# Kernel optimization log

Measured on AMD Instinct MI355X. Metric: run time of the kernel, lower is better.

Reference implementation:

```python
"""Hybrid decoder layer with parallel head groups (Hymba-style integration).

One layer (DEPTH = 1) over the residual stream x: (BATCH, SEQ, D_MODEL) float32.
  h   = RMSNorm(x)
  P   = h @ w_in            single combined input projection, columns partitioned into
        [NSA q | NSA k/v for compressed, selected, window branches | NSA branch gates | gMLP u,v]
  A   = native sparse attention head group (16 query heads, 4 KV groups, ALiBi, QK-norm)
  Bm  = chunked gMLP spatial-gating head group (8 channel groups, causal 128x128 mixing per group)
  x   = x + concat(A, Bm) @ w_out
  x   = x + ConvFFN(RMSNorm(x))   gated MLP with causal depthwise conv (width 3) before the activation
Output: (BATCH, SEQ, D_MODEL).
"""
import numpy as np
import jax
import jax.numpy as jnp
from jax import lax

D_MODEL = 2048
BATCH = 4
SEQ = 4096
DEPTH = 1

D_MIX = D_MODEL
NSA_HEADS = 16
NSA_KV_GROUPS = 4
NSA_REP = NSA_HEADS // NSA_KV_GROUPS
HEAD_DIM = 64
NSA_WIDTH = NSA_HEADS * HEAD_DIM
GMLP_WIDTH = D_MIX - NSA_WIDTH
GMLP_GROUPS = 8
GMLP_GROUP_DIM = GMLP_WIDTH // GMLP_GROUPS
GMLP_CHUNK = 128
CMP_BLOCK = 32
CMP_STRIDE = 16
CMP_HIDDEN = 256
SEL_BLOCK = 64
SEL_TOPK = 16
WINDOW = 512
Q_BLOCK = 128
N_BRANCH = 3
Q_COLS = NSA_WIDTH
KV_COLS = NSA_KV_GROUPS * HEAD_DIM
GATE_COLS = NSA_HEADS * N_BRANCH
IN_COLS = Q_COLS + 6 * KV_COLS + GATE_COLS + 2 * GMLP_WIDTH
D_FF = 5632
CONV_WIDTH = 3
NORM_EPS = 1e-6
LN_EPS = 1e-5
NEG_BIG = -1e30
SEL_BIG = 1e9


def _rms_norm(x, w):
    xf = x.astype(jnp.float32)
    y = xf * lax.rsqrt(jnp.mean(xf * xf, axis=-1, keepdims=True) + NORM_EPS)
    return (y * w.astype(jnp.float32)).astype(x.dtype)


def _layer_norm(x, w, b):
    xf = x.astype(jnp.float32)
    mu = jnp.mean(xf, axis=-1, keepdims=True)
    var = jnp.mean(jnp.square(xf - mu), axis=-1, keepdims=True)
    y = (xf - mu) * lax.rsqrt(var + LN_EPS)
    return (y * w.astype(jnp.float32) + b.astype(jnp.float32)).astype(x.dtype)


def _masked_softmax(s, mask):
    s = jnp.where(mask, s, NEG_BIG)
    m = jnp.max(s, axis=-1, keepdims=True)
    e = jnp.where(mask, jnp.exp(s - m), 0.0)
    return e / jnp.maximum(jnp.sum(e, axis=-1, keepdims=True), 1e-30)


def _alibi_slopes(n):
    return np.power(2.0, -8.0 * np.arange(1, n + 1) / n).astype(np.float32)


def _cmp_sel_overlap(n_cmp, n_sel):
    start = np.arange(n_cmp)[:, None] * CMP_STRIDE
    s0 = np.arange(n_sel)[None, :] * SEL_BLOCK
    return ((start < s0 + SEL_BLOCK) & (start + CMP_BLOCK > s0)).astype(np.float32)


def _compress(raw, idx, pos, w1, w2):
    blk = raw[:, idx] + pos[None, None, :, None, :]
    b, n, l, g, d = blk.shape
    blk = blk.transpose(0, 3, 1, 2, 4).reshape(b, g, n, l * d)
    return jax.nn.gelu(blk @ w1) @ w2


def _nsa(q, kc_raw, vc_raw, ks, vs, kw, vw, gate_logits, q_norm_w, k_norm_w, cmp_pos, cmp_w1, cmp_w2):
    B, T, _ = q.shape
    G, R, Dh = NSA_KV_GROUPS, NSA_REP, HEAD_DIM
    n_cmp = (T - CMP_BLOCK) // CMP_STRIDE + 1
    n_sel = T // SEL_BLOCK
    k_sel = min(SEL_TOPK, n_sel)
    n_qb = T // Q_BLOCK

    q = _rms_norm(q.reshape(B, T, NSA_HEADS, Dh), q_norm_w) * (Dh ** -0.5)
    q = q.reshape(B, T, G, R, Dh).transpose(0, 2, 3, 1, 4)
    gates = jax.nn.sigmoid(gate_logits.astype(jnp.float32))
    gates = gates.reshape(B, T, G, R, N_BRANCH).transpose(0, 2, 3, 1, 4)

    def kv_heads(a):
        return a.reshape(B, T, G, Dh)

    idx_c = np.arange(n_cmp)[:, None] * CMP_STRIDE + np.arange(CMP_BLOCK)[None, :]
    kc = _rms_norm(_compress(kv_heads(kc_raw), idx_c, cmp_pos[0], cmp_w1[0], cmp_w2[0]), k_norm_w[0])
    vc = _compress(kv_heads(vc_raw), idx_c, cmp_pos[1], cmp_w1[1], cmp_w2[1])
    cmp_end = jnp.asarray(idx_c[:, -1].astype(np.int32))
    cmp_center = jnp.asarray(idx_c.mean(axis=1).astype(np.float32))
    overlap = jnp.asarray(_cmp_sel_overlap(n_cmp, n_sel))

    ks = _rms_norm(kv_heads(ks), k_norm_w[1]).transpose(0, 2, 1, 3).reshape(B, G, n_sel, SEL_BLOCK, Dh)
    vs = kv_heads(vs).transpose(0, 2, 1, 3).reshape(B, G, n_sel, SEL_BLOCK, Dh)

    pad = ((0, 0), (0, 0), (WINDOW, 0), (0, 0))
    kw = jnp.pad(_rms_norm(kv_heads(kw), k_norm_w[2]).transpose(0, 2, 1, 3), pad)
    vw = jnp.pad(kv_heads(vw).transpose(0, 2, 1, 3), pad)

    slopes = jnp.asarray(_alibi_slopes(NSA_HEADS).reshape(G, R))[None, :, :, None, None]
    b_idx = jnp.arange(B)[:, None, None, None]
    g_idx = jnp.arange(G)[None, :, None, None]
    sel_off = jnp.arange(SEL_BLOCK, dtype=jnp.int32)
    win_off = jnp.arange(WINDOW + Q_BLOCK, dtype=jnp.int32)
    blk_ids = jnp.arange(n_sel, dtype=jnp.int32)

    def attend_block(qb):
        q0 = qb * Q_BLOCK
        qblk = lax.dynamic_slice_in_dim(q, q0, Q_BLOCK, axis=3)
        gblk = lax.dynamic_slice_in_dim(gates, q0, Q_BLOCK, axis=3)
        t = q0 + jnp.arange(Q_BLOCK, dtype=jnp.int32)
        tf = t.astype(jnp.float32)

        s_c = jnp.einsum('bgrqd,bgnd->bgrqn', qblk, kc).astype(jnp.float32)
        s_c = s_c - slopes * (tf[:, None] - cmp_center[None, :])
        p_c = _masked_softmax(s_c, cmp_end[None, :] <= t[:, None])
        o_c = jnp.einsum('bgrqn,bgnd->bgrqd', p_c.astype(vc.dtype), vc)

        imp = jnp.einsum('bgrqn,nj->bgqj', p_c, overlap)
        cur = t[:, None] // SEL_BLOCK
        valid = blk_ids[None, :] <= cur
        forced = (blk_ids[None, :] == 0) | (blk_ids[None, :] == cur) | (blk_ids[None, :] == cur - 1)
        score = jnp.where(valid, jnp.where(forced, SEL_BIG, imp), -SEL_BIG)
        top_val, top_idx = lax.top_k(score, k_sel)
        kg = ks[b_idx, g_idx, top_idx]
        vg = vs[b_idx, g_idx, top_idx]
        pos = top_idx[..., None] * SEL_BLOCK + sel_off
        m_s = (top_val > -0.5 * SEL_BIG)[..., None] & (pos <= t[:, None, None])
        s_s = jnp.einsum('bgrqd,bgqkld->bgrqkl', qblk, kg).astype(jnp.float32)
        s_s = s_s - slopes[..., None] * (tf[:, None, None] - pos.astype(jnp.float32))[:, :, None]
        n_keys = k_sel * SEL_BLOCK
        p_s = _masked_softmax(s_s.reshape(B, G, R, Q_BLOCK, n_keys),
                              m_s.reshape(B, G, 1, Q_BLOCK, n_keys)).reshape(s_s.shape)
        o_s = jnp.einsum('bgrqkl,bgqkld->bgrqd', p_s.astype(vg.dtype), vg)

        kwb = lax.dynamic_slice_in_dim(kw, q0, WINDOW + Q_BLOCK, axis=2)
        vwb = lax.dynamic_slice_in_dim(vw, q0, WINDOW + Q_BLOCK, axis=2)
        posw = q0 - WINDOW + win_off
        dist = t[:, None] - posw[None, :]
        m_w = (posw[None, :] >= 0) & (dist >= 0) & (dist < WINDOW)
        s_w = jnp.einsum('bgrqd,bgkd->bgrqk', qblk, kwb).astype(jnp.float32)
        s_w = s_w - slopes * dist.astype(jnp.float32)
        p_w = _masked_softmax(s_w, m_w)
        o_w = jnp.einsum('bgrqk,bgkd->bgrqd', p_w.astype(vwb.dtype), vwb)

        o = gblk[..., 0:1] * o_c + gblk[..., 1:2] * o_s + gblk[..., 2:3] * o_w
        return o.astype(q.dtype)

    out = lax.map(attend_block, jnp.arange(n_qb, dtype=jnp.int32))
    return out.transpose(1, 0, 4, 2, 3, 5).reshape(B, T, NSA_WIDTH)


def _spatial_gating(z, ln_w, ln_b, sw, sb):
    B, T, _ = z.shape
    u, v = jnp.split(jax.nn.gelu(z), 2, axis=-1)
    v = _layer_norm(v, ln_w, ln_b)
    v = v.reshape(B, T // GMLP_CHUNK, GMLP_CHUNK, GMLP_GROUPS, GMLP_GROUP_DIM)
    causal = jnp.tril(jnp.ones((GMLP_CHUNK, GMLP_CHUNK), dtype=bool))
    w = jnp.where(causal[None], sw, jnp.zeros_like(sw))
    v_mix = jnp.einsum('gts,bnsgc->bntgc', w, v) + sb.T[None, None, :, :, None]
    return u * v_mix.reshape(B, T, GMLP_WIDTH)


def _conv_ffn(x, w_up, conv_w, conv_b, w_down):
    h = x @ w_up
    T = h.shape[1]
    hp = jnp.pad(h, ((0, 0), (CONV_WIDTH - 1, 0), (0, 0)))
    h = conv_b + sum(conv_w[k] * hp[:, k:k + T] for k in range(CONV_WIDTH))
    gate, up = jnp.split(h, 2, axis=-1)
    return (jax.nn.silu(gate) * up) @ w_down


def setup_inputs(seed: int = 0) -> dict:
    key = jax.random.key(seed)
    ks = jax.random.split(key, 18)
    f32 = jnp.float32
    nrm = lambda k, shape, s: jax.random.normal(k, shape, f32) * s
    return {
        "x": nrm(ks[0], (BATCH, SEQ, D_MODEL), 1.0),
        "attn_norm_w": 1.0 + nrm(ks[1], (D_MODEL,), 0.02),
        "w_in": nrm(ks[2], (D_MODEL, IN_COLS), D_MODEL ** -0.5),
        "q_norm_w": 1.0 + nrm(ks[3], (HEAD_DIM,), 0.02),
        "k_norm_w": 1.0 + nrm(ks[4], (N_BRANCH, HEAD_DIM), 0.02),
        "cmp_pos": nrm(ks[5], (2, CMP_BLOCK, HEAD_DIM), 0.1),
        "cmp_w1": nrm(ks[6], (2, CMP_BLOCK * HEAD_DIM, CMP_HIDDEN), (CMP_BLOCK * HEAD_DIM) ** -0.5),
        "cmp_w2": nrm(ks[7], (2, CMP_HIDDEN, HEAD_DIM), CMP_HIDDEN ** -0.5),
        "gmlp_ln_w": 1.0 + nrm(ks[8], (GMLP_WIDTH,), 0.02),
        "gmlp_ln_b": nrm(ks[9], (GMLP_WIDTH,), 0.02),
        "spatial_w": nrm(ks[10], (GMLP_GROUPS, GMLP_CHUNK, GMLP_CHUNK), 0.5 * GMLP_CHUNK ** -0.5),
        "spatial_b": 1.0 + nrm(ks[11], (GMLP_GROUPS, GMLP_CHUNK), 0.1),
        "w_out": nrm(ks[12], (D_MIX, D_MODEL), D_MIX ** -0.5),
        "ffn_norm_w": 1.0 + nrm(ks[13], (D_MODEL,), 0.02),
        "w_up": nrm(ks[14], (D_MODEL, 2 * D_FF), D_MODEL ** -0.5),
        "conv_w": nrm(ks[15], (CONV_WIDTH, 2 * D_FF), CONV_WIDTH ** -0.5),
        "conv_b": nrm(ks[16], (2 * D_FF,), 0.02),
        "w_down": nrm(ks[17], (D_FF, D_MODEL), D_FF ** -0.5),
    }


def reference(x, attn_norm_w, w_in, q_norm_w, k_norm_w, cmp_pos, cmp_w1, cmp_w2, gmlp_ln_w, gmlp_ln_b,
              spatial_w, spatial_b, w_out, ffn_norm_w, w_up, conv_w, conv_b, w_down):
    splits = [int(c) for c in np.cumsum([Q_COLS] + [KV_COLS] * 6 + [GATE_COLS])]
    for _ in range(DEPTH):
        h = _rms_norm(x, attn_norm_w)
        proj = h @ w_in
        q, kc, vc, ksl, vsl, kwn, vwn, gl, z = jnp.split(proj, splits, axis=-1)
        a = _nsa(q, kc, vc, ksl, vsl, kwn, vwn, gl, q_norm_w, k_norm_w, cmp_pos, cmp_w1, cmp_w2)
        b = _spatial_gating(z, gmlp_ln_w, gmlp_ln_b, spatial_w, spatial_b)
        x = x + jnp.concatenate([a, b], axis=-1) @ w_out
        x = x + _conv_ffn(_rms_norm(x, ffn_norm_w), w_up, conv_w, conv_b, w_down)
    return x
```

## Files before the change

kernel.hip:

```cpp
#include <hip/hip_runtime.h>
#include <cstdio>
#include <cstdint>

constexpr int D_MODEL = 2048, BATCH = 4, SEQ = 4096, MTOK = BATCH * SEQ;
constexpr int IN_COLS = 4656, NPROJ = 4864;
constexpr int D_FF = 5632, N_UP = 2 * D_FF;
constexpr int NBG = 16;
constexpr size_t KVSZ = (size_t)NBG * SEQ * 64;
constexpr float LOG2E = 1.4426950408889634f;

constexpr size_t MiB = 1u << 20;
constexpr size_t WS_CTL = 0;
constexpr size_t WS_WIN = 1 * MiB, WS_WOUT = 20 * MiB, WS_WUP = 28 * MiB, WS_WDOWN = 72 * MiB, WS_W1C = 94 * MiB;
constexpr size_t WS_SMALL = 96 * MiB;
constexpr size_t SM_BIASP = 0, SM_BIAS1 = 65536, SM_R2 = 131072, SM_W2T = 196608  , SM_SWB = 262144  ;
constexpr size_t WS_XN = 97 * MiB;
constexpr size_t WS_Q = 161 * MiB;
constexpr size_t WS_KV6 = 193 * MiB;
constexpr size_t WS_U = 241 * MiB, WS_GV = 273 * MiB;
constexpr size_t WS_GATES = 305 * MiB;
constexpr size_t WS_VSTAT = 308 * MiB;
constexpr size_t WS_KC = 310 * MiB, WS_VC = 310 * MiB + 524288;
constexpr size_t WS_HC = 311 * MiB;
constexpr size_t WS_AB = 315 * MiB;
// ... 376 lines not shown
            PG8_LDA(At, 1, 1); PG8_STAGE(PG8_SA(1, 0), a3, voffA);
            PG8_BAR; PG8_WAIT_L(0); PG8_MMA(1, 0, At, B0); PG8_BAR; PG8_SCHED;
            PG8_STAGE(PG8_SB(1, 1), b3 + hstepB, voffB);
            PG8_WAIT_V(6); PG8_BAR; PG8_MMA(1, 1, At, B1); PG8_BAR;
            }
        }
        if constexpr (ALIGN_EPI) { if (wr == 0) PG8_BAR; }
        if constexpr (!Epi::AFTER_DRAIN) { E(acc, cur, wr, wc, fr, fq); S.done(cur); }
        if (!has_next) break;
#pragma unroll
        for (int a = 0; a < 2; ++a)
#pragma unroll
            for (int b = 0; b < 2; ++b)
#pragma unroll
                for (int m = 0; m < 4; ++m)
#pragma unroll
                    for (int n = 0; n < 2; ++n) acc[a][b][m][n] = (f32x4){0.f, 0.f, 0.f, 0.f};
        cur = nxt; cA = nA; cB = nB; ++ui;
        if constexpr (ALIGN_EPI) { if (wr == 1) PG8_BAR; }
    }
    PG8_WAIT_V(0);
    if constexpr (!ALIGN_EPI) { if (wr == 0) PG8_BAR; }
    PG8_BAR;
    if constexpr (Epi::AFTER_DRAIN) { E.fused(acc, cur, wr, wc, fr, fq, lds, wid, lane); S.done(cur); }
#undef PG8_SA
#undef PG8_SB
#undef PG8_STAGE
#undef PG8_LDA
#undef PG8_LDB
#undef PG8_MMA
#undef PG8_WAIT_V
#undef PG8_WAIT_L
#undef PG8_BAR
#undef PG8_SCHED
}
}
constexpr int NWAVES = 8;
template <class RowMap>
__device__ __forceinline__ void transpose_item(const float* __restrict__ W, int K, int N, bf16_t* WT, const float* __restrict__ kscale, RowMap rm, LAS float* scr, int item, int lane) {
    const int nblk = (N + 31) / 32, kb = item / nblk, nb = item % nblk, k0 = 64 * kb, n0 = 32 * nb;
    const int nr = n0 + (lane & 31);
    float v[32];
#pragma unroll
    for (int i = 0; i < 32; ++i) { const int kk = 2 * i + (lane >> 5); v[i] = (nr < N) ? W[(size_t)(k0 + kk) * N + nr] : 0.f; }
    if (kscale) {
#pragma unroll
        for (int i = 0; i < 32; ++i) v[i] *= kscale[k0 + 2 * i + (lane >> 5)];
    }
#pragma unroll
    for (int i = 0; i < 32; ++i) scr[(2 * i + (lane >> 5)) * 33 + (lane & 31)] = v[i];
    asm volatile("s_waitcnt lgkmcnt(0)" ::: "memory");
    const int c = lane & 7;
#pragma unroll
    for (int j = 0; j < 4; ++j) { const int nl = (lane >> 3) + 8 * j, n = n0 + nl;
        if (n < N) { const LAS float* s = scr + (8 * c) * 33 + nl;
            u32x4_t o; o.x = pk2(s[0 * 33], s[1 * 33]); o.y = pk2(s[2 * 33], s[3 * 33]); o.z = pk2(s[4 * 33], s[5 * 33]); o.w = pk2(s[6 * 33], s[7 * 33]);
            *(u32x4_t*)(WT + (size_t)rm(n) * K + k0 + 8 * c) = o; } }
    asm volatile("s_waitcnt lgkmcnt(0)" ::: "memory");
}
struct RmIdent { __device__ __forceinline__ int operator()(int n) const { return n; } };
struct RmWin {
    __device__ __forceinline__ int operator()(int c) const {
        const int nc = c < 2560 ? c : (c < 2608 ? 4608 + (c - 2560) : 2560 + (c - 2608));
        const int tile = nc >> 8, L = nc & 255, wc = L >> 6, bj = (L >> 5) & 1, j = L & 31;
        return tile * 256 + 128 * bj + 32 * wc + j;
    }
};
struct RmWup {
    __device__ __forceinline__ int operator()(int c) const { const int up = c >= D_FF, cc = up ? c - D_FF : c; return (cc >> 7) * 256 + up * 128 + (cc & 127); }
};

struct Ptrs {
    const float* in[18]; float* out; unsigned char* ws;
};

__device__ __forceinline__ void p0_prologue(const Ptrs& P, LAS unsigned char* lds, int vcu, int G, const int wave) {
    const int lane = fresh_lane();
    LAS float* scr = (LAS float*)(lds + wave * 16384);
    const int gw = vcu * NWAVES + wave, NGW = G * NWAVES;
    unsigned char* ws = P.ws;
    bf16_t* WinT = (bf16_t*)(ws + WS_WIN); bf16_t* WoutT = (bf16_t*)(ws + WS_WOUT); bf16_t* WupT = (bf16_t*)(ws + WS_WUP); bf16_t* WdownT = (bf16_t*)(ws + WS_WDOWN); bf16_t* W1cT = (bf16_t*)(ws + WS_W1C);
    const float* x = P.in[0]; const float* attn_norm_w = P.in[1]; const float* w_in = P.in[2]; const float* cmp_pos = P.in[5]; const float* cmp_w1 = P.in[6];
    const float* w_out = P.in[12]; const float* ffn_norm_w = P.in[13]; const float* w_up = P.in[14]; const float* w_down = P.in[17];
    constexpr int I_IN = 32 * 146, I_OUT = 32 * 64, I_UP = 32 * 352, I_DOWN = 88 * 64, I_W1 = 32 * 8, I_W2 = 4 * 2;
    constexpr int NITEMS = I_IN + I_OUT + I_UP + I_DOWN + 2 * I_W1 + 2 * I_W2;
    for (int it = gw; it < NITEMS; it += NGW) {
        int r = it;
        if (r < I_IN) { transpose_item(w_in, 2048, IN_COLS, WinT, nullptr, RmWin(), scr, r, lane); continue; } r -= I_IN;
        if (r < I_OUT) { transpose_item(w_out, 2048, 2048, WoutT, nullptr, RmIdent(), scr, r, lane); continue; } r -= I_OUT;
        if (r < I_UP) { transpose_item(w_up, 2048, N_UP, WupT, ffn_norm_w, RmWup(), scr, r, lane); continue; } r -= I_UP;
        if (r < I_DOWN) { transpose_item(w_down, D_FF, 2048, WdownT, nullptr, RmIdent(), scr, r, lane); continue; } r -= I_DOWN;
        if (r < I_W1) { transpose_item(cmp_w1, 2048, 256, W1cT, nullptr, RmIdent(), scr, r, lane); continue; } r -= I_W1;
        if (r < I_W1) { transpose_item(cmp_w1 + (size_t)2048 * 256, 2048, 256, W1cT + (size_t)256 * 2048, nullptr, RmIdent(), scr, r, lane); continue; } r -= I_W1;
        { const int kv = r >= I_W2 ? 1 : 0; transpose_item(P.in[7] + (size_t)kv * 256 * 64, 256, 64, (bf16_t*)(ws + WS_SMALL + SM_W2T) + (size_t)kv * 64 * 256, nullptr, RmIdent(), scr, r - kv * I_W2, lane); }
    }
    for (int i = gw * 64 + lane; i < 8 * 16384; i += NGW * 64) { const int t = (i >> 7) & 127, sx = i & 127; ((bf16_t*)(ws + WS_SMALL + SM_SWB))[i] = (bf16_t)(sx <= t ? f2bf(P.in[10][i]) : 0u); }
    for (int p = gw; p < 256; p += NGW) {
        const int L = 64 * ((p >> 5) & 3) + 32 * (p >> 7) + (p & 31);
        if (L >= 48) { u32x4_t z = {0u, 0u, 0u, 0u}; u32x4_t* d = (u32x4_t*)(WinT + (size_t)(18 * 256 + p) * 2048);
#pragma unroll
            for (int j = 0; j < 4; ++j) d[lane + 64 * j] = z; }
    }
    bf16_t* XN = (bf16_t*)(ws + WS_XN);
    for (int m = gw; m < MTOK; m += 2 * NGW) {
        const int m2 = m + NGW;
        const f32x4_t* xr = (const f32x4_t*)(x + (size_t)m * D_MODEL) + lane;
        const f32x4_t* xr2 = (const f32x4_t*)(x + (size_t)(m2 < MTOK ? m2 : m) * D_MODEL) + lane;
        f32x4_t v[8], v2[8]; float s = 0.f, s2 = 0.f;
#pragma unroll
        for (int j = 0; j < 8; ++j) { v[j] = xr[64 * j]; v2[j] = xr2[64 * j]; }
#pragma unroll
        for (int j = 0; j < 8; ++j) { s += (v[j][0] * v[j][0] + v[j][1] * v[j][1]) + (v[j][2] * v[j][2] + v[j][3] * v[j][3]); s2 += (v2[j][0] * v2[j][0] + v2[j][1] * v2[j][1]) + (v2[j][2] * v2[j][2] + v2[j][3] * v2[j][3]); }
        const float r = __builtin_amdgcn_rsqf(wave_sum(s) * (1.0f / D_MODEL) + 1e-6f), r2 = __builtin_amdgcn_rsqf(wave_sum(s2) * (1.0f / D_MODEL) + 1e-6f);
        u32x2_t* o8 = (u32x2_t*)(XN + (size_t)m * D_MODEL) + lane; u32x2_t* o82 = (u32x2_t*)(XN + (size_t)m2 * D_MODEL) + lane;
#pragma unroll
        for (int j = 0; j < 8; ++j) { const f32x4_t w = ((const f32x4_t*)attn_norm_w)[lane + 64 * j];
            u32x2_t o; o.x = pk2(v[j][0] * r * w[0], v[j][1] * r * w[1]); o.y = pk2(v[j][2] * r * w[2], v[j][3] * r * w[3]); o8[64 * j] = o;
            if (m2 < MTOK) { u32x2_t q; q.x = pk2(v2[j][0] * r2 * w[0], v2[j][1] * r2 * w[1]); q.y = pk2(v2[j][2] * r2 * w[2], v2[j][3] * r2 * w[3]); o82[64 * j] = q; } }
    }
    float* BIASP = (float*)(ws + WS_SMALL + SM_BIASP);
    for (int it = gw; it < 64; it += NGW) {
        const int kv = it >> 5, kc = it & 31; f32x4_t a = {0.f, 0.f, 0.f, 0.f};
        const float* pp = cmp_pos + kv * 2048 + kc * 64; const float* w1 = cmp_w1 + ((size_t)kv * 2048 + kc * 64) * 256;
        for (int k = 0; k < 64; ++k) { const f32x4_t w = ((const f32x4_t*)(w1 + (size_t)k * 256))[lane]; a += w * pp[k]; }
        ((f32x4_t*)(BIASP + (size_t)it * 256))[lane] = a;
    }
}

__device__ __forceinline__ void bias1_stage(unsigned char* ws, int idx  ) {
    const float* BIASP = (const float*)(ws + WS_SMALL + SM_BIASP); float* BIAS1 = (float*)(ws + WS_SMALL + SM_BIAS1);
    const int kv = idx >> 8, j = idx & 255; float s = 0.f;
    for (int kc = 0; kc < 32; ++kc) s += BIASP[(size_t)(kv * 32 + kc) * 256 + j];
    BIAS1[idx] = s;
}
__device__ __forceinline__ void cmp2_row(const Ptrs& P, int R, int lane) {
    unsigned char* ws = P.ws; const bf16_t* HC = (const bf16_t*)(ws + WS_HC);
    const int kv = R >> 12, rr = R & 4095, n = rr & 255;
    bf16_t* dst = (bf16_t*)(ws + (kv ? WS_VC : WS_KC)) + (size_t)rr * 64 + lane;
    if (n == 255) { *dst = 0; return; }
    const float* w2 = P.in[7] + (size_t)kv * 256 * 64;
    const u32x2_t hr = *(const u32x2_t*)(HC + (size_t)R * 256 + 4 * lane);
    float h[4] = {__uint_as_float(hr.x << 16), __uint_as_float(hr.x & 0xffff0000u), __uint_as_float(hr.y << 16), __uint_as_float(hr.y & 0xffff0000u)};
    float o = 0.f;
    for (int jj = 0; jj < 64; ++jj) {
#pragma unroll
        for (int i = 0; i < 4; ++i) o += __shfl(h[i], jj) * w2[(size_t)(4 * jj + i) * 64 + lane];
    }
    if (kv == 0) { const float ss = wave_sum(o * o); o *= __builtin_amdgcn_rsqf(ss * (1.0f / 64.0f) + 1e-6f) * P.in[4][lane]; }
    *dst = (bf16_t)f2bf(o);
}

__device__ __forceinline__ void gmlp_unit_v1(const Ptrs& P, LAS unsigned char* lds, int unit, const int wave_s) {
    unsigned char* ws = P.ws; const int tid = fresh_tid(wave_s);
    const int g = unit & 7, chunk = (unit >> 3) & 31, b = unit >> 8; const int m0 = b * SEQ + chunk * 128;
    LAS float* vn = (LAS float*)lds; LAS float* Wl = (LAS float*)(lds + 65536); LAS float* st = (LAS float*)(lds + 131072);
    const bf16_t* GV = (const bf16_t*)(ws + WS_GV); const bf16_t* U = (const bf16_t*)(ws + WS_U); const float* VSTAT = (const float*)(ws + WS_VSTAT);
    bf16_t* AB = (bf16_t*)(ws + WS_AB);
    const float* ln_w = P.in[8]; const float* ln_b = P.in[9]; const float* sw = P.in[10]; const float* sb = P.in[11];
    if (tid < 128) { const float* p = VSTAT + (size_t)(m0 + tid) * 32; float s1 = 0.f, s2 = 0.f;
#pragma unroll
        for (int i = 0; i < 16; ++i) { s1 += p[2 * i]; s2 += p[2 * i + 1]; }
        const float mean = s1 * (1.0f / 1024.0f); float var = s2 * (1.0f / 1024.0f) - mean * mean; var = var < 0.f ? 0.f : var;
        st[2 * tid] = mean; st[2 * tid + 1] = __builtin_amdgcn_rsqf(var + 1e-5f); }
    for (int i = 0; i < 32; ++i) { const int idx = tid + 512 * i, t = idx >> 7, s = idx & 127; Wl[idx] = (s <= t) ? sw[(size_t)g * 16384 + idx] : 0.f; }
    __syncthreads();
#pragma unroll
    for (int i = 0; i < 4; ++i) { const int idx = tid + 512 * i, s = idx >> 4, c8 = idx & 15;
        const u32x4_t raw = *(const u32x4_t*)(GV + (size_t)(m0 + s) * 1024 + g * 128 + 8 * c8); float f[8]; unpack8(raw, f);
        const float mean = st[2 * s], rstd = st[2 * s + 1];
#pragma unroll
        for (int e = 0; e < 8; ++e) { const int c = g * 128 + 8 * c8 + e; vn[s * 128 + 8 * c8 + e] = (f[e] - mean) * rstd * ln_w[c] + ln_b[c]; } }
    __syncthreads();
    const int c = tid & 127, tq = tid >> 7;
    for (int i = 0; i < 8; ++i) {
        const int t0 = 4 * (tq + 4 * i); float a0 = 0.f, a1 = 0.f, a2 = 0.f, a3 = 0.f;
        for (int s4 = 0; s4 <= t0; s4 += 4) {
            const f32x4_t w0 = *(const LAS f32x4_t*)(Wl + (t0 + 0) * 128 + s4), w1 = *(const LAS f32x4_t*)(Wl + (t0 + 1) * 128 + s4), w2 = *(const LAS f32x4_t*)(Wl + (t0 + 2) * 128 + s4), w3 = *(const LAS f32x4_t*)(Wl + (t0 + 3) * 128 + s4);
#pragma unroll
            for (int k = 0; k < 4; ++k) { const float v = vn[(s4 + k) * 128 + c]; a0 += w0[k] * v; a1 += w1[k] * v; a2 += w2[k] * v; a3 += w3[k] * v; }
        }
        const float av[4] = {a0, a1, a2, a3};
#pragma unroll
        for (int k = 0; k < 4; ++k) { const int t = t0 + k; const size_t row = (size_t)(m0 + t);
            const float uu = bf2f(U[row * 1024 + g * 128 + c]); AB[row * 2048 + 1024 + g * 128 + c] = (bf16_t)f2bf(uu * (av[k] + sb[g * 128 + t])); }
    }
    __syncthreads();
}

__device__ __forceinline__ void conv_item(const Ptrs& P, int b, int idx) {
    const int t = idx / 704, c8 = idx % 704, c0 = 8 * c8, j = c0 >> 7, i0 = c0 & 127;
    const bf16_t* HID = (const bf16_t*)(P.ws + WS_HID); const float* cw = P.in[15]; const float* cb = P.in[16];
    float gt[8], up[8];
#pragma unroll
    for (int e = 0; e < 8; ++e) { gt[e] = cb[c0 + e]; up[e] = cb[D_FF + c0 + e]; }
#pragma unroll
    for (int k = 0; k < 3; ++k) { const int tt = t - 2 + k; if (tt < 0) continue;
        float hg[8], hu[8]; unpack8(*(const u32x4_t*)(HID + (size_t)tt * N_UP + 256 * j + i0), hg); unpack8(*(const u32x4_t*)(HID + (size_t)tt * N_UP + 256 * j + 128 + i0), hu);
#pragma unroll
        for (int e = 0; e < 8; ++e) { gt[e] += cw[(size_t)k * N_UP + c0 + e] * hg[e]; up[e] += cw[(size_t)k * N_UP + D_FF + c0 + e] * hu[e]; } }
    float r[8];
#pragma unroll
    for (int e = 0; e < 8; ++e) r[e] = gt[e] * sigmoidf_(gt[e]) * up[e];
    u32x4_t o; o.x = pk2(r[0], r[1]); o.y = pk2(r[2], r[3]); o.z = pk2(r[4], r[5]); o.w = pk2(r[6], r[7]);
    *(u32x4_t*)((bf16_t*)(P.ws + WS_G) + ((size_t)b * SEQ + t) * D_FF + c0) = o;
}

namespace nsa {
using bf16x8 = __attribute__((ext_vector_type(8))) short;
using s16x4 = __attribute__((ext_vector_type(4))) short;
using f32x16 = __attribute__((ext_vector_type(16))) float;
typedef float f32x2_t __attribute__((ext_vector_type(2))); typedef __bf16 bf16x2_t __attribute__((ext_vector_type(2)));
constexpr int L_K = 0, L_V = 16384, L_WSF = 32768, L_OST = 34816, L_IMP = 100352, L_MASK = 116736, L_WU = 117248, L_END = 117312;
constexpr int SLOTB = 8192;
constexpr float THR = 8.0f;
#define NSA_SBAR() __builtin_amdgcn_sched_barrier(0)
__device__ __forceinline__ int crow(int r, int hi) { return (r & 3) + 8 * (r >> 2) + 4 * hi; }
__device__ __forceinline__ void glds16(const void* gbase  , unsigned voff  , unsigned lds_dst) { unsigned keep;
    asm volatile("s_mov_b32 %0, m0\n\ts_mov_b32 m0, %3\n\ts_nop 0\n\tglobal_load_lds_dwordx4 %1, %2\n\ts_mov_b32 m0, %0" : "=&s"(keep) : "v"(voff), "s"(gbase), "s"(lds_dst) : "memory"); }
__device__ __forceinline__ unsigned cvtpk_s(float lo, float hi) { f32x2_t v = {lo, hi}; bf16x2_t b = __builtin_convertvector(v, bf16x2_t); return __builtin_bit_cast(unsigned, b); }
#define NSA_WAIT_BAR() asm volatile("s_waitcnt vmcnt(0) lgkmcnt(0)\n\ts_barrier" ::: "memory")

__device__ __forceinline__ void qkt(f32x16& p0, f32x16& p1, LAS const char* Kslot, const bf16x8 (&qr)[4], int r32, int hi) {
    LAS const char* kb = Kslot + hi * 1024 + r32 * 16;
#pragma unroll
    for (int d0 = 0; d0 < 4; ++d0) {
        const bf16x8 b0 = *(LAS const bf16x8*)(kb + d0 * 2048);
        const bf16x8 b1 = *(LAS const bf16x8*)(kb + d0 * 2048 + 512);
        p0 = __builtin_amdgcn_mfma_f32_32x32x16_bf16(b0, qr[d0], p0, 0, 0, 0); p1 = __builtin_amdgcn_mfma_f32_32x32x16_bf16(b1, qr[d0], p1, 0, 0, 0);
    }
}
struct VFrag { s16x4 lo[2][4], hi[2][4]; };
__device__ __forceinline__ void vload(VFrag& f, int vb) {
#pragma unroll
    for (int d0 = 0; d0 < 2; ++d0)
#pragma unroll
        for (int ks = 0; ks < 4; ++ks) {
            asm volatile("ds_read_b64_tr_b16 %0,%1 offset:%c2" : "=&v"(f.lo[d0][ks]) : "v"(vb), "i"(d0 * 4096 + ks * 1024) : "memory");
            asm volatile("ds_read_b64_tr_b16 %0,%1 offset:%c2" : "=&v"(f.hi[d0][ks]) : "v"(vb), "i"(d0 * 4096 + ks * 1024 + 512) : "memory"); }
}
__device__ __forceinline__ void pvmma(f32x16 (&o)[2], VFrag& f, bf16x8 pa0, bf16x8 pa1, bf16x8 pa2, bf16x8 pa3) {
    asm volatile("s_waitcnt lgkmcnt(0)" : "+v"(f.lo[0][0]), "+v"(f.lo[0][1]), "+v"(f.lo[0][2]), "+v"(f.lo[0][3]), "+v"(f.hi[0][0]), "+v"(f.hi[0][1]), "+v"(f.hi[0][2]), "+v"(f.hi[0][3]) :: "memory");
    asm volatile("" : "+v"(f.lo[1][0]), "+v"(f.lo[1][1]), "+v"(f.lo[1][2]), "+v"(f.lo[1][3]), "+v"(f.hi[1][0]), "+v"(f.hi[1][1]), "+v"(f.hi[1][2]), "+v"(f.hi[1][3]));
    NSA_SBAR();
#pragma unroll
    for (int d0 = 0; d0 < 2; ++d0) {
#define NSA_PK(k) (bf16x8){f.lo[d0][k][0], f.lo[d0][k][1], f.lo[d0][k][2], f.lo[d0][k][3], f.hi[d0][k][0], f.hi[d0][k][1], f.hi[d0][k][2], f.hi[d0][k][3]}
        o[d0] = __builtin_amdgcn_mfma_f32_32x32x16_bf16(pa0, NSA_PK(0), o[d0], 0, 0, 0);
        o[d0] = __builtin_amdgcn_mfma_f32_32x32x16_bf16(pa1, NSA_PK(1), o[d0], 0, 0, 0);
        o[d0] = __builtin_amdgcn_mfma_f32_32x32x16_bf16(pa2, NSA_PK(2), o[d0], 0, 0, 0);
        o[d0] = __builtin_amdgcn_mfma_f32_32x32x16_bf16(pa3, NSA_PK(3), o[d0], 0, 0, 0);
#undef NSA_PK
    }
}
__device__ __forceinline__ void pv(f32x16 (&o)[2], int vb, bf16x8 pa0, bf16x8 pa1, bf16x8 pa2, bf16x8 pa3) { VFrag f; vload(f, vb); pvmma(o, f, pa0, pa1, pa2, pa3); }
__device__ __forceinline__ float rowmax32(const f32x16& p0, const f32x16& p1) {
    float a = __builtin_fmaxf(p0[0], p1[0]);
#pragma unroll
    for (int r = 1; r < 16; ++r) a = __builtin_fmaxf(a, __builtin_fmaxf(p0[r], p1[r]));
    auto rr = __builtin_amdgcn_permlane32_swap(__float_as_uint(a), __float_as_uint(a), false, false);
    return __builtin_fmaxf(__uint_as_float(rr[0]), __uint_as_float(rr[1]));
}
struct State { float m, l; f32x16 o[2]; };
__device__ __forceinline__ void state_init(State& s) { s.m = -1e30f; s.l = 0.f; s.o[0] = f32x16{}; s.o[1] = f32x16{}; }

template <int BMUL, int MASK, bool LOADV>
__device__ __forceinline__ void tile_scores(f32x16& p0, f32x16& p1, LAS const char* Kslot, const bf16x8 (&qr)[4], const f32x16& bk, float c0, float b32, int lim, int r32, int hi, VFrag& vf, int vb) {
#pragma unroll
    for (int r = 0; r < 16; ++r) { const float b = (BMUL == 1) ? bk[r] + c0 : __builtin_fmaf(bk[r], (float)BMUL, c0); p0[r] = b; p1[r] = b + b32; }
    qkt(p0, p1, Kslot, qr, r32, hi);
    if (LOADV) vload(vf, vb);
    const int limh = lim - 4 * hi;
#pragma unroll
    for (int r = 0; r < 16; ++r) {
        const int kk = (r & 3) + 8 * (r >> 2);
        if (MASK == 1) { if (!(kk <= limh)) p0[r] = -INFINITY; if (!(kk + 32 <= limh)) p1[r] = -INFINITY; }
        if (MASK == 2) { if (!(kk > limh)) p0[r] = -INFINITY; if (!(kk + 32 > limh)) p1[r] = -INFINITY; }
        if (MASK == 3) { if (!(kk < limh)) p0[r] = -INFINITY; if (!(kk + 32 < limh)) p1[r] = -INFINITY; }
    }
}
__device__ __forceinline__ float tile_ref(const State& st, float rb0, bool rowlive) { return (st.m < -1e29f && rowlive) ? rb0 : st.m; }
__device__ __forceinline__ void tile_softmax_pv(State& st, f32x16& p0, f32x16& p1, float mref, VFrag& vf, LAS float* wsf, int r32, int hi) {
    float a0 = p0[0], a1 = p1[0];
#pragma unroll
    for (int r = 1; r < 16; ++r) { a0 = __builtin_fmaxf(a0, p0[r]); a1 = __builtin_fmaxf(a1, p1[r]); }
    float mx = __builtin_fmaxf(a0, a1);
    { auto rr = __builtin_amdgcn_permlane32_swap(__float_as_uint(mx), __float_as_uint(mx), false, false); mx = __builtin_fmaxf(__uint_as_float(rr[0]), __uint_as_float(rr[1])); }
    if (__any(mx > THR)) {
// ... 131 lines not shown
            } else {
                imp0[0] += carry; imp1[0] += pl0[3];
#pragma unroll
                for (int a = 1; a < 4; ++a) { imp0[a] += pl0[a - 1]; imp1[a] += pl1[a - 1]; }
            }
            carry = pl1[3];
#pragma unroll
            for (int a = 0; a < 4; ++a) {
                imp0[a] += __shfl_xor(imp0[a], 1); imp0[a] += __shfl_xor(imp0[a], 2); imp1[a] += __shfl_xor(imp1[a], 1); imp1[a] += __shfl_xor(imp1[a], 2);
                if (hq == 0) { IMP[tl * 64 + 16 * c + 2 * a + hi] = imp0[a]; IMP[tl * 64 + 16 * c + 8 + 2 * a + hi] = imp1[a]; }
            }
            NSA_WAIT_BAR();
        }
        tc += nct;
    }
    unsigned long long wu = 0ull;
    if (qt < 16) {
        wu = (2ull << qt) - 1ull;
        if (lane < 8) { MASK[2 * (8 * wid + lane)] = (unsigned)wu; MASK[2 * (8 * wid + lane) + 1] = (unsigned)(wu >> 32); }
    } else {
        const int j = lane; const bool valid = j <= qt, forced = (j == 0) || (j == qt) || (j == qt - 1);
        for (int k = 0; k < 8; ++k) {
            const float imp = IMP[(8 * wid + k) * 64 + j];
            const float scv = valid ? (forced ? 1e9f : imp) : -1e9f;
            const unsigned fb = __float_as_uint(scv), key = fb ^ ((fb >> 31) ? 0xffffffffu : 0x80000000u);
            unsigned T = 0u;
#pragma unroll
            for (int bit = 31; bit >= 0; --bit) { const unsigned cand = T | (1u << bit); if (__builtin_popcountll(__ballot(key >= cand)) >= 16) T = cand; }
            const unsigned long long gt = __ballot(key > T), eq = __ballot(key == T);
            const int need = 16 - __builtin_popcountll(gt);
            const int before = (int)__builtin_amdgcn_mbcnt_hi((unsigned)(eq >> 32), __builtin_amdgcn_mbcnt_lo((unsigned)eq, 0u));
            const bool sel = (key > T) || ((key == T) && (before < need));
            const unsigned long long mk = __ballot(sel && (scv > -0.5e9f));
            wu |= mk;
            if (lane == 0) { MASK[2 * (8 * wid + k)] = (unsigned)mk; MASK[2 * (8 * wid + k) + 1] = (unsigned)(mk >> 32); }
        }
    }
    if (lane == 0) { WU[2 * wid] = (unsigned)wu; WU[2 * wid + 1] = (unsigned)(wu >> 32); }
    NSA_WAIT_BAR();
    unsigned long long uni = 0ull;
#pragma unroll
    for (int w = 0; w < 8; ++w) uni |= ((unsigned long long)WU[2 * w]) | (((unsigned long long)WU[2 * w + 1]) << 32);
    uni = ((unsigned long long)__builtin_amdgcn_readfirstlane((unsigned)uni)) | (((unsigned long long)__builtin_amdgcn_readfirstlane((unsigned)(uni >> 32))) << 32);
    const unsigned long long mymask = ((unsigned long long)MASK[2 * tl]) | (((unsigned long long)MASK[2 * tl + 1]) << 32);
    {
        state_init(st);
        unsigned long long rem = uni;
        int j = 63 - __builtin_clzll(rem); rem &= ~(1ull << j);
        for (int i = 0;; ++i) {
            const int slot = (tc + i) & 1; const bool more = rem != 0ull;
            int jn = 0;
            if (more) { jn = 63 - __builtin_clzll(rem); rem &= ~(1ull << jn); NSA_DMA_K(KSb, jn, slot ^ 1); NSA_DMA_V(VSb, jn, slot ^ 1); }
            if ((wu >> j) & 1ull) {
                const bool live = ((mymask >> j) & 1ull) != 0ull;
                const float rb0 = sl2 * (float)(64 * j - t0), mref = tile_ref(st, rb0, live), c0 = live ? rb0 + hoff_t - mref : -INFINITY;
                if (j == qt) tile_scores<1, 1, true>(p0, p1, Kbase + slot * SLOTB, qr, bk, c0, b32t, tl, r32, hi, vf, vb0 + slot * SLOTB);
                else tile_scores<1, 0, true>(p0, p1, Kbase + slot * SLOTB, qr, bk, c0, b32t, 0, r32, hi, vf, vb0 + slot * SLOTB);
                tile_softmax_pv(st, p0, p1, mref, vf, wsf, r32, hi);
            }
            NSA_WAIT_BAR();
            if (!more) break;
            j = jn;
        }
        if (wid == 0 && lane == 0) nxt_ticket = qbase + (int)__hip_atomic_fetch_add(qctr, 1u, __ATOMIC_RELAXED, __HIP_MEMORY_SCOPE_AGENT);
        fold_branch<false>(ostg, st, gate[1], wsf, r32, hi);
    }
    {
#pragma unroll
        for (int i = 0; i < 4; ++i) { const int row = i * 8 + (lane >> 3), ch = lane & 7;
            const f32x4_t v0 = *(LAS const f32x4_t*)(ostg + row * 64 + ch * 8), v1 = *(LAS const f32x4_t*)(ostg + row * 64 + ch * 8 + 4);
            u32x4_t v; v.x = cvtpk_s(v0[0], v0[1]); v.y = cvtpk_s(v0[2], v0[3]); v.z = cvtpk_s(v1[0], v1[1]); v.w = cvtpk_s(v1[2], v1[3]);
            *(u32x4_t*)(AB + (m0 + 8 * wid + (row >> 2)) * 2048 + 256 * g + (row & 3) * 64 + ch * 8) = v; }
    }
    NSA_WAIT_BAR();
#undef NSA_DMA_K
#undef NSA_DMA_V
    return nxt_ticket;
}
constexpr int L_QS = 145416;
__device__ __forceinline__ void nsa_phase(const Ptrs& P, LAS unsigned char* lds, int bid, int G, const int wave_s) {
    unsigned* qctr = (unsigned*)(P.ws + WS_CTL) + 3584;
    LAS int* qs = (LAS int*)(lds + L_QS);
    int k = bid;
    while (k < 1024) {
        const int qt = 63 - (k >> 4), g = 3 - ((k >> 2) & 3), b = k & 3;
        const int nxt = nsa_unit(P, lds, b * 4 + g, qt, wave_s, qctr, G);
        if (wave_s == 0 && fresh_lane() == 0) *qs = nxt;
        NSA_WAIT_BAR();
        k = __builtin_amdgcn_readfirstlane(*qs);
    }
}
}

namespace p2 {
using nsa::bf16x8; using nsa::f32x16; using nsa::s16x4; using nsa::crow; using nsa::glds16; using nsa::cvtpk_s;
#define P2_WAIT_BAR() asm volatile("s_waitcnt vmcnt(0) lgkmcnt(0)\n\ts_barrier" ::: "memory")
constexpr int CB_BUF = 40960;
constexpr int CP_STRIDE = 65;
__device__ __forceinline__ void compress_unit(const Ptrs& P, LAS unsigned char* lds, int u, const int wave_s) {
    unsigned char* ws = P.ws;
    const int lane = fresh_lane(), r32 = lane & 31, hi = lane >> 5, wid = wave_s;
    const int kv = u >> 6, bg = (u >> 2) & 15, n0 = 64 * (u & 3);
    const bf16_t* Ag = (const bf16_t*)(ws + WS_KV6) + (size_t)kv * KVSZ + (size_t)bg * SEQ * 64 + (size_t)n0 * 1024;
    const bf16_t* Bg = (const bf16_t*)(ws + WS_W1C) + (size_t)kv * 256 * 2048;
    const unsigned lds0 = (unsigned)(uintptr_t)lds;
    const unsigned aoff = (unsigned)(lane * 1024 + wid * 8) * 2u, boff = (unsigned)(lane * 2048 + wid * 8) * 2u;
    const unsigned dstw = lds0 + wid * 1024;
#define P2_DMA_TILE(kt, buf) do { const unsigned d_ = (unsigned)__builtin_amdgcn_readfirstlane(dstw + (buf) * CB_BUF); \
        glds16(Ag + (kt) * 64, aoff, d_); \
        _Pragma("unroll") for (int ct_ = 0; ct_ < 4; ++ct_) glds16(Bg + (size_t)ct_ * 64 * 2048 + (kt) * 64, boff, d_ + 8192u * (ct_ + 1)); } while (0)
    const int ct = wid >> 1, half = wid & 1, ncol0 = 64 * ct + 32 * half;
    f32x16 hT[2]; hT[0] = f32x16{}; hT[1] = f32x16{};
    P2_DMA_TILE(0, 0); P2_WAIT_BAR();
    for (int kt = 0; kt < 32; ++kt) {
        const int buf = kt & 1;
        if (kt + 1 < 32) P2_DMA_TILE(kt + 1, buf ^ 1);
        LAS const char* sa = (LAS const char*)(lds + buf * CB_BUF) + hi * 1024 + r32 * 16;
        LAS const char* sb = (LAS const char*)(lds + buf * CB_BUF + 8192 * (ct + 1)) + half * 512 + hi * 1024 + r32 * 16;
#pragma unroll
        for (int d0 = 0; d0 < 4; ++d0) {
            const bf16x8 bf = *(LAS const bf16x8*)(sb + d0 * 2048), a0 = *(LAS const bf16x8*)(sa + d0 * 2048), a1 = *(LAS const bf16x8*)(sa + d0 * 2048 + 512);
            hT[0] = __builtin_amdgcn_mfma_f32_32x32x16_bf16(bf, a0, hT[0], 0, 0, 0);
            hT[1] = __builtin_amdgcn_mfma_f32_32x32x16_bf16(bf, a1, hT[1], 0, 0, 0);
        }
        P2_WAIT_BAR();
    }
    const float* bias1 = (const float*)(ws + WS_SMALL + SM_BIAS1) + kv * 256 + ncol0;
    bf16x8 hb[2][2];
#pragma unroll
    for (int mt = 0; mt < 2; ++mt) {
        float g[16];
#pragma unroll
        for (int r = 0; r < 16; ++r) g[r] = gelu_tanh(hT[mt][r] + bias1[crow(r, hi)]);
#pragma unroll
        for (int s = 0; s < 2; ++s) { u32x4_t w; w.x = cvtpk_s(g[8 * s], g[8 * s + 1]); w.y = cvtpk_s(g[8 * s + 2], g[8 * s + 3]); w.z = cvtpk_s(g[8 * s + 4], g[8 * s + 5]); w.w = cvtpk_s(g[8 * s + 6], g[8 * s + 7]);
            hb[mt][s] = __builtin_bit_cast(bf16x8, w); }
    }
    const bf16_t* w2t = (const bf16_t*)(ws + WS_SMALL + SM_W2T) + (size_t)kv * 64 * 256;
    f32x16 oT[2][2];
#pragma unroll
    for (int dt = 0; dt < 2; ++dt)
#pragma unroll
        for (int mt = 0; mt < 2; ++mt) oT[dt][mt] = f32x16{};
#pragma unroll
    for (int dt = 0; dt < 2; ++dt)
#pragma unroll
        for (int s = 0; s < 2; ++s) {
            const bf16_t* wp = w2t + (size_t)(32 * dt + r32) * 256 + ncol0 + 16 * s + 4 * hi;
            const u32x2_t lo = *(const u32x2_t*)wp, hi2 = *(const u32x2_t*)(wp + 8);
            const u32x4_t wv = {lo.x, lo.y, hi2.x, hi2.y}; const bf16x8 wf = __builtin_bit_cast(bf16x8, wv);
#pragma unroll
            for (int mt = 0; mt < 2; ++mt) oT[dt][mt] = __builtin_amdgcn_mfma_f32_32x32x16_bf16(wf, hb[mt][s], oT[dt][mt], 0, 0, 0);
        }
    LAS float* part = (LAS float*)lds + wid * 64 * CP_STRIDE;
#pragma unroll
    for (int dt = 0; dt < 2; ++dt)
#pragma unroll
        for (int mt = 0; mt < 2; ++mt)
#pragma unroll
            for (int r = 0; r < 16; ++r) part[(32 * mt + r32) * CP_STRIDE + 32 * dt + crow(r, hi)] = oT[dt][mt][r];
    P2_WAIT_BAR();
    {
        const int tid = wid * 64 + lane, m = tid >> 3, dg = tid & 7;
        float o[8];
#pragma unroll
        for (int e = 0; e < 8; ++e) { float s = 0.f;
#pragma unroll
            for (int w = 0; w < 8; ++w) s += ((LAS const float*)lds)[(w * 64 + m) * CP_STRIDE + 8 * dg + e];
            o[e] = s; }
// ... 241 lines not shown
```

Baseline: 1.791 ms.

## Defer w_out/w_up/w_down transposes into tail of NSA work queue

Moves the bf16 transposes of w_out, w_up and w_down out of the prologue and runs them as extra work-queue items after the NSA attention units. Blocks that finish attention early pull these chunks from the same atomic ticket counter, so the transpose work fills the load-imbalance tail instead of delaying the start. It relies on those transposed weights not being read until after the NSA phase, and it reuses the NSA LDS scratch for the transposes.

```diff
diff --git a/kernel.hip b/kernel.hip
--- a/kernel.hip
+++ b/kernel.hip
@@ -482,14 +482,12 @@
     bf16_t* WinT = (bf16_t*)(ws + WS_WIN); bf16_t* WoutT = (bf16_t*)(ws + WS_WOUT); bf16_t* WupT = (bf16_t*)(ws + WS_WUP); bf16_t* WdownT = (bf16_t*)(ws + WS_WDOWN); bf16_t* W1cT = (bf16_t*)(ws + WS_W1C);
     const float* x = P.in[0]; const float* attn_norm_w = P.in[1]; const float* w_in = P.in[2]; const float* cmp_pos = P.in[5]; const float* cmp_w1 = P.in[6];
     const float* w_out = P.in[12]; const float* ffn_norm_w = P.in[13]; const float* w_up = P.in[14]; const float* w_down = P.in[17];
-    constexpr int I_IN = 32 * 146, I_OUT = 32 * 64, I_UP = 32 * 352, I_DOWN = 88 * 64, I_W1 = 32 * 8, I_W2 = 4 * 2;
-    constexpr int NITEMS = I_IN + I_OUT + I_UP + I_DOWN + 2 * I_W1 + 2 * I_W2;
+    constexpr int I_IN = 32 * 146, I_W1 = 32 * 8, I_W2 = 4 * 2;
+    constexpr int NITEMS = I_IN + 2 * I_W1 + 2 * I_W2;
+    (void)w_out; (void)w_up; (void)w_down; (void)ffn_norm_w; (void)WoutT; (void)WupT; (void)WdownT;
     for (int it = gw; it < NITEMS; it += NGW) {
         int r = it;
         if (r < I_IN) { transpose_item(w_in, 2048, IN_COLS, WinT, nullptr, RmWin(), scr, r, lane); continue; } r -= I_IN;
-        if (r < I_OUT) { transpose_item(w_out, 2048, 2048, WoutT, nullptr, RmIdent(), scr, r, lane); continue; } r -= I_OUT;
-        if (r < I_UP) { transpose_item(w_up, 2048, N_UP, WupT, ffn_norm_w, RmWup(), scr, r, lane); continue; } r -= I_UP;
-        if (r < I_DOWN) { transpose_item(w_down, D_FF, 2048, WdownT, nullptr, RmIdent(), scr, r, lane); continue; } r -= I_DOWN;
         if (r < I_W1) { transpose_item(cmp_w1, 2048, 256, W1cT, nullptr, RmIdent(), scr, r, lane); continue; } r -= I_W1;
         if (r < I_W1) { transpose_item(cmp_w1 + (size_t)2048 * 256, 2048, 256, W1cT + (size_t)256 * 2048, nullptr, RmIdent(), scr, r, lane); continue; } r -= I_W1;
         { const int kv = r >= I_W2 ? 1 : 0; transpose_item(P.in[7] + (size_t)kv * 256 * 64, 256, 64, (bf16_t*)(ws + WS_SMALL + SM_W2T) + (size_t)kv * 64 * 256, nullptr, RmIdent(), scr, r - kv * I_W2, lane); }
@@ -603,6 +601,20 @@
     for (int e = 0; e < 8; ++e) r[e] = gt[e] * sigmoidf_(gt[e]) * up[e];
     u32x4_t o; o.x = pk2(r[0], r[1]); o.y = pk2(r[2], r[3]); o.z = pk2(r[4], r[5]); o.w = pk2(r[6], r[7]);
     *(u32x4_t*)((bf16_t*)(P.ws + WS_G) + ((size_t)b * SEQ + t) * D_FF + c0) = o;
+}
+
+constexpr int LW_OUT = 32 * 64, LW_UP = 32 * 352, LW_DOWN = 88 * 64, LW_ITEMS = LW_OUT + LW_UP + LW_DOWN, LW_CHUNKS = LW_ITEMS / 64;
+static_assert(LW_ITEMS % 64 == 0, "late weight items per chunk");
+__device__ __forceinline__ void late_weight_chunk(const Ptrs& P, LAS unsigned char* lds, int chunk, const int wave) {
+    const int lane = fresh_lane();
+    LAS float* scr = (LAS float*)(lds + wave * 16384);
+    unsigned char* ws = P.ws;
+    for (int i = 0; i < 8; ++i) {
+        int r = chunk * 64 + i * 8 + wave;
+        if (r < LW_OUT) { transpose_item(P.in[12], 2048, 2048, (bf16_t*)(ws + WS_WOUT), nullptr, RmIdent(), scr, r, lane); continue; } r -= LW_OUT;
+        if (r < LW_UP) { transpose_item(P.in[14], 2048, N_UP, (bf16_t*)(ws + WS_WUP), P.in[13], RmWup(), scr, r, lane); continue; } r -= LW_UP;
+        transpose_item(P.in[17], D_FF, 2048, (bf16_t*)(ws + WS_WDOWN), nullptr, RmIdent(), scr, r, lane);
+    }
 }
 
 namespace nsa {
@@ -900,9 +912,16 @@
     unsigned* qctr = (unsigned*)(P.ws + WS_CTL) + 3584;
     LAS int* qs = (LAS int*)(lds + L_QS);
     int k = bid;
-    while (k < 1024) {
-        const int qt = 63 - (k >> 4), g = 3 - ((k >> 2) & 3), b = k & 3;
-        const int nxt = nsa_unit(P, lds, b * 4 + g, qt, wave_s, qctr, G);
+    while (k < 1024 + LW_CHUNKS) {
+        int nxt;
+        if (k < 1024) {
+            const int qt = 63 - (k >> 4), g = 3 - ((k >> 2) & 3), b = k & 3;
+            nxt = nsa_unit(P, lds, b * 4 + g, qt, wave_s, qctr, G);
+        } else {
+            nxt = 0;
+            if (wave_s == 0 && fresh_lane() == 0) nxt = G + (int)__hip_atomic_fetch_add(qctr, 1u, __ATOMIC_RELAXED, __HIP_MEMORY_SCOPE_AGENT);
+            late_weight_chunk(P, lds, k - 1024, wave_s);
+        }
         if (wave_s == 0 && fresh_lane() == 0) *qs = nxt;
         NSA_WAIT_BAR();
         k = __builtin_amdgcn_readfirstlane(*qs);
```

Result: no change. 1.777 ms (-0.7%).
